# Optimization experiments

Measured on AMD Instinct MI355X. Metric: run time of the kernel, lower is better.

The kernel has to match this reference:

```python
"""Hybrid YOCO-style decoder trunk: stick-breaking self-attention layers, then sliding-window GQA layers with attention sinks that share one K/V.

Inputs:  x (BATCH, SEQ, D_MODEL) float32 plus learned parameters (see setup_inputs).
Output:  (BATCH, SEQ, D_MODEL) float32.

Layers 0..N_A-1 : x += StickBreakingAttn(RMSNorm(x)); x += SqReLU-MLP(RMSNorm(x))
shared K/V      : K, V = RMSNorm(x) @ W_kv + b_kv, from the stream after the last A layer (incl. its MLP)
Layers N_A..    : x += SWA-GQA-with-sinks(RMSNorm(x); shared K, V; T5 relative bias); x += SqReLU-MLP(RMSNorm(x))
final RMSNorm.
"""
import math
import jax, jax.numpy as jnp
from jax import lax

D_MODEL = 1024
BATCH = 8
SEQ = 4096
DEPTH = 4

N_A_LAYERS = DEPTH // 2
N_B_LAYERS = DEPTH - N_A_LAYERS

HEAD_DIM = 64
SB_HEADS = D_MODEL // HEAD_DIM
SWA_Q_HEADS = D_MODEL // HEAD_DIM
SWA_KV_HEADS = SWA_Q_HEADS // 8
SWA_GROUP = SWA_Q_HEADS // SWA_KV_HEADS
WINDOW = 128
BLOCK = 128
D_FF = 4 * D_MODEL
NUM_BUCKETS = 32
MAX_EXACT = NUM_BUCKETS // 2
MAX_DISTANCE = 128
EPS = 1e-5
NEG_INF = -1e30


def rmsnorm(x, g):
    xf = x.astype(jnp.float32)
    y = xf * lax.rsqrt(jnp.mean(xf * xf, axis=-1, keepdims=True) + EPS)
    return (y * g.astype(jnp.float32)).astype(x.dtype)


def sq_relu_mlp(x, w_up, w_down):
    u = jax.nn.relu(x @ w_up)
    return (u * u) @ w_down


def stick_breaking_attention(x, w_qkv, w_o):
    """A[t,s] = beta_ts * prod_{s<j<t}(1-beta_tj), beta = sigmoid(q.k/sqrt(d)), s < t only; o_t = sum_s A[t,s] v_s."""
    b, s_len, _ = x.shape
    nb = s_len // BLOCK
    scale = 1.0 / math.sqrt(HEAD_DIM)
    q, k, v = jnp.split(x @ w_qkv, 3, axis=-1)
    q = q.reshape(b, nb, BLOCK, SB_HEADS, HEAD_DIM).transpose(1, 0, 3, 2, 4)
    k = k.reshape(b, s_len, SB_HEADS, HEAD_DIM).transpose(0, 2, 1, 3)
    v = v.reshape(b, s_len, SB_HEADS, HEAD_DIM).transpose(0, 2, 1, 3)
    key_pos = jnp.arange(s_len)

    def one_block(args):
        q_blk, blk = args
        z = jnp.einsum('bhqd,bhkd->bhqk', q_blk, k, preferred_element_type=jnp.float32) * scale
        q_pos = blk * BLOCK + jnp.arange(BLOCK)
        causal = key_pos[None, :] < q_pos[:, None]
        log_1m = jnp.where(causal, jax.nn.log_sigmoid(-z), 0.0)
        after = lax.cumsum(log_1m, axis=3, reverse=True) - log_1m
        w = jnp.where(causal, jnp.exp(jax.nn.log_sigmoid(z) + after), 0.0)
        return jnp.einsum('bhqk,bhkd->bhqd', w.astype(v.dtype), v)

    o = lax.map(one_block, (q, jnp.arange(nb)))
    o = o.transpose(1, 0, 3, 2, 4).reshape(b, s_len, SB_HEADS * HEAD_DIM)
    return o @ w_o


def t5_bucket(n):
    """Causal T5 bucketing of distance n = t - s >= 0 into NUM_BUCKETS log-spaced buckets."""
    nf = jnp.maximum(n, 1).astype(jnp.float32)
    large = MAX_EXACT + (jnp.log(nf / MAX_EXACT) / math.log(MAX_DISTANCE / MAX_EXACT)
                         * (NUM_BUCKETS - MAX_EXACT)).astype(jnp.int32)
    large = jnp.minimum(large, NUM_BUCKETS - 1)
    return jnp.where(n < MAX_EXACT, n, large)


def band_distance():
    qi = jnp.arange(BLOCK)[:, None]
    kj = jnp.arange(2 * BLOCK)[None, :]
    return qi + BLOCK - kj


def relative_bias_band(rel_bias):
    bucket = t5_bucket(jnp.maximum(band_distance(), 0))
    bias = rel_bias.astype(jnp.float32)[bucket]
    return bias.transpose(2, 0, 1).reshape(SWA_KV_HEADS, SWA_GROUP, BLOCK, 2 * BLOCK)


def band_valid(nb):
    dist = band_distance()
    key_pos = jnp.arange(nb)[:, None, None] * BLOCK - BLOCK + jnp.arange(2 * BLOCK)[None, None, :]
    return (dist >= 0) & (dist < WINDOW) & (key_pos >= 0)


def to_band(t):
    """(B,S,G,dh) -> (B,nb,2*BLOCK,G,dh): keys of previous and current block for each query block."""
    b, s_len, g, dh = t.shape
    nb = s_len // BLOCK
    prev = jnp.pad(t, ((0, 0), (BLOCK, 0), (0, 0), (0, 0)))[:, :s_len].reshape(b, nb, BLOCK, g, dh)
    cur = t.reshape(b, nb, BLOCK, g, dh)
    return jnp.concatenate([prev, cur], axis=2)


def shared_kv(h, kv_norm, w_kv, b_kv):
    b, s_len, _ = h.shape
    kv = rmsnorm(h, kv_norm) @ w_kv + b_kv
    k, v = jnp.split(kv, 2, axis=-1)
    k = k.reshape(b, s_len, SWA_KV_HEADS, HEAD_DIM)
    v = v.reshape(b, s_len, SWA_KV_HEADS, HEAD_DIM)
    return to_band(k), to_band(v)


def swa_sink_attention(x, k_band, v_band, w_q, b_q, sinks, w_o, b_o, bias_band, valid):
    """Sliding-window GQA; softmax over window keys plus one learned sink logit per head."""
    b, s_len, _ = x.shape
    nb = s_len // BLOCK
    scale = 1.0 / math.sqrt(HEAD_DIM)
    q = (x @ w_q + b_q).reshape(b, nb, BLOCK, SWA_KV_HEADS, SWA_GROUP, HEAD_DIM)
    s = jnp.einsum('bnqgrd,bnkgd->bngrqk', q, k_band, preferred_element_type=jnp.float32) * scale
    s = s + bias_band[None, None]
    s = jnp.where(valid[None, :, None, None], s, NEG_INF)
    sink = jnp.broadcast_to(sinks.astype(jnp.float32).reshape(SWA_KV_HEADS, SWA_GROUP, 1, 1),
                            s.shape[:-1] + (1,))
    p = jax.nn.softmax(jnp.concatenate([s, sink], axis=-1), axis=-1)[..., :-1]
    o = jnp.einsum('bngrqk,bnkgd->bnqgrd', p.astype(v_band.dtype), v_band)
    return o.reshape(b, s_len, SWA_Q_HEADS * HEAD_DIM) @ w_o + b_o


def setup_inputs(seed: int = 0) -> dict:
    key = jax.random.key(seed)
    ks = jax.random.split(key, 20)
    f32 = jnp.float32

    def nrm(k, shape, fan_in):
        return jax.random.normal(k, shape, f32) * fan_in ** -0.5

    def gain(k, shape):
        return 1.0 + 0.02 * jax.random.normal(k, shape, f32)

    kv_width = 2 * SWA_KV_HEADS * HEAD_DIM
    return {
        "x": jax.random.normal(ks[0], (BATCH, SEQ, D_MODEL), f32),
        "a_norm": gain(ks[1], (N_A_LAYERS, D_MODEL)),
        "a_wqkv": nrm(ks[2], (N_A_LAYERS, D_MODEL, 3 * SB_HEADS * HEAD_DIM), D_MODEL),
        "a_wo": nrm(ks[3], (N_A_LAYERS, SB_HEADS * HEAD_DIM, D_MODEL), SB_HEADS * HEAD_DIM),
        "kv_norm": gain(ks[4], (D_MODEL,)),
        "w_kv": nrm(ks[5], (D_MODEL, kv_width), D_MODEL),
        "b_kv": 0.02 * jax.random.normal(ks[6], (kv_width,), f32),
        "b_norm": gain(ks[7], (N_B_LAYERS, D_MODEL)),
        "b_wq": nrm(ks[8], (N_B_LAYERS, D_MODEL, SWA_Q_HEADS * HEAD_DIM), D_MODEL),
        "b_bq": 0.02 * jax.random.normal(ks[9], (N_B_LAYERS, SWA_Q_HEADS * HEAD_DIM), f32),
        "b_sinks": 0.5 * jax.random.normal(ks[10], (N_B_LAYERS, SWA_Q_HEADS), f32),
        "b_wo": nrm(ks[11], (N_B_LAYERS, SWA_Q_HEADS * HEAD_DIM, D_MODEL), SWA_Q_HEADS * HEAD_DIM),
        "b_bo": 0.02 * jax.random.normal(ks[12], (N_B_LAYERS, D_MODEL), f32),
        "rel_bias": 0.5 * jax.random.normal(ks[13], (NUM_BUCKETS, SWA_Q_HEADS), f32),
        "mlp_norm": gain(ks[14], (DEPTH, D_MODEL)),
        "mlp_up": nrm(ks[15], (DEPTH, D_MODEL, D_FF), D_MODEL),
        "mlp_down": nrm(ks[16], (DEPTH, D_FF, D_MODEL), D_FF),
        "final_norm": gain(ks[17], (D_MODEL,)),
    }


def reference(x, a_norm, a_wqkv, a_wo, kv_norm, w_kv, b_kv, b_norm, b_wq, b_bq, b_sinks,
              b_wo, b_bo, rel_bias, mlp_norm, mlp_up, mlp_down, final_norm):
    nb = x.shape[1] // BLOCK
    bias_band = relative_bias_band(rel_bias)
    valid = band_valid(nb)
    h = x
    k_band = v_band = None
    for layer in range(DEPTH):
        if layer < N_A_LAYERS:
            h = h + stick_breaking_attention(rmsnorm(h, a_norm[layer]), a_wqkv[layer], a_wo[layer])
        else:
            j = layer - N_A_LAYERS
            if j == 0:
                k_band, v_band = shared_kv(h, kv_norm, w_kv, b_kv)
            h = h + swa_sink_attention(rmsnorm(h, b_norm[j]), k_band, v_band, b_wq[j], b_bq[j],
                                       b_sinks[j], b_wo[j], b_bo[j], bias_band, valid)
        h = h + sq_relu_mlp(rmsnorm(h, mlp_norm[layer]), mlp_up[layer], mlp_down[layer])
    return rmsnorm(h, final_norm)
```

## Files before the change

kernel.hip:

```cpp
#include <hip/hip_runtime.h>
#include <hip/hip_cooperative_groups.h>
#include <cstdio>
#include <cstdint>
namespace cg = cooperative_groups;
namespace pg8 {
#define PG8_LAS __attribute__((address_space(3)))
typedef unsigned short bf16_t;
typedef short bf16x8 __attribute__((ext_vector_type(8)));
typedef float f32x4 __attribute__((ext_vector_type(4)));
typedef unsigned u32x4 __attribute__((ext_vector_type(4)));
constexpr int BM = 256, BK = 64, HALF = 128, HTB = HALF * BK * 2  , STAGE_BYTES = 8 * HTB, NXCD = 8, WGM = 8;

__host__ __device__ __forceinline__ int lds_byte(int r, int c) { const int st = (r >> 4) * 2 + (c >> 5), rr = r & 15, cc = c & 31, ob = rr * 64 + cc * 2; return st * 1024 + (ob ^ (((ob >> 9) & 1) << 5)); }
__host__ __device__ __forceinline__ void stage_rc(int b, int& R, int& C) { const int st = b / 1024, sb = b % 1024, swz = sb ^ (((sb >> 9) & 1) << 5); R = (st >> 1) * 16 + swz / 64; C = (st & 1) * 32 + (swz % 64) / 2; }
__host__ __device__ __forceinline__ int perm32(int rho) { const int n = rho >> 4, i = rho & 15; return 8 * (i >> 2) + 4 * n + (i & 3); }

struct Unit { int pm, pn; };
struct Gemm { const bf16_t* A; const bf16_t* Bt; int M, N, K; };

struct StaticOrder {
    int nM, nN, nwg, G, c;
    __host__ __device__ void init(int M, int N, int G_, int c_) { nM = M / BM; nN = N / BM; nwg = nM * nN; G = G_; c = c_; }
    __host__ __device__ bool next(int i, Unit& u) const {
        const long L = (long)i * G + c; if (L >= nwg) return false;
// ... 110 lines not shown
        for (int bj = 0; bj < 2; ++bj)
#pragma unroll
            for (int n = 0; n < 2; ++n) bv[bj][n] = bias ? *(const f32x4*)(bias + col0 + bj * HALF + n * 16) : (f32x4){0.f, 0.f, 0.f, 0.f};
#pragma unroll
        for (int ai = 0; ai < 2; ++ai)
#pragma unroll
            for (int m = 0; m < 4; ++m) { const int row = row0 + ai * HALF + m * 16; const size_t off = (size_t)row * DM + col0; float s = 0.f;
#pragma unroll
                for (int bj = 0; bj < 2; ++bj)
#pragma unroll
                    for (int n = 0; n < 2; ++n) { const f32x4 bs = *(const f32x4*)(base + off + bj * HALF + n * 16); const f32x4 v = bs + acc[ai][bj][m][n] + bv[bj][n];
                        *(f32x4*)(out + off + bj * HALF + n * 16) = v; u32x2 w; w.x = cvt_pk_bf16(v[0], v[1]); w.y = cvt_pk_bf16(v[2], v[3]);
                        *(u32x2*)(hb + off + bj * HALF + n * 16) = w; s += (v[0] * v[0] + v[1] * v[1]) + (v[2] * v[2] + v[3] * v[3]); }
                s += __shfl_xor(s, 16); s += __shfl_xor(s, 32);
                if (fq == 0) atomicAdd(ssq_out + row, s);
                asm volatile("" ::: "memory"); }
    }
};

template <class Epi, class Sched, bool ALIGN_EPI = false, bool SP2 = false>
__device__ __forceinline__ void gemm_phase(PG8_LAS unsigned char* lds, const Gemm g, const Sched& S, const Epi& E) {
    int tid_l = threadIdx.x; asm volatile("" : "+v"(tid_l));
    const int tid = tid_l, wid = __builtin_amdgcn_readfirstlane(tid >> 6), lane = tid & 63, wr = wid >> 2, wc = wid & 3, fr = lane & 15, fq = lane >> 4;
    const int K = g.K, nt = K / BK;
    unsigned voffA[2], voffB[2];
#pragma unroll
    for (int i = 0; i < 2; ++i) { int R, C; stage_rc(tid * 16 + i * 8192, R, C); const int Rb = Epi::PERM ? ((R & ~31) + perm32(R & 31)) : R;
        voffA[i] = (unsigned)(R * K + C) * 2u; voffB[i] = (unsigned)(Rb * K + C) * 2u; }
    const size_t kstep = (size_t)(BK * 2);
    const size_t hstep = (size_t)HALF * K * 2;
    const size_t tstep = 2 * hstep;
    const unsigned ldsw = (unsigned)wid * 1024u;
    const int aoff = lds_byte(wr * 64 + fr, fq * 8), boff = lds_byte(wc * 32 + fr, fq * 8);
#define PG8_SA(b, h) (((b) * 2 + (h)) * HTB)
#define PG8_SB(b, h) ((4 + (b) * 2 + (h)) * HTB)
#define PG8_STAGE(bufoff, gbase, voff) do { _Pragma("unroll") for (int _i = 0; _i < 2; ++_i) \
        __builtin_amdgcn_global_load_lds((const unsigned*)((const char*)(gbase) + (voff)[_i]), (PG8_LAS unsigned*)(lds + (bufoff) + ldsw + _i * 8192), 16, 0, 0); } while (0)
#define PG8_LDA(dst, b, h) do { _Pragma("unroll") for (int m = 0; m < 4; ++m) _Pragma("unroll") for (int k = 0; k < 2; ++k) dst[m][k] = *(const PG8_LAS bf16x8*)(lds + PG8_SA(b, h) + aoff + m * 2048 + k * 1024); } while (0)
#define PG8_LDB(dst, b, h) do { _Pragma("unroll") for (int n = 0; n < 2; ++n) _Pragma("unroll") for (int k = 0; k < 2; ++k) dst[n][k] = *(const PG8_LAS bf16x8*)(lds + PG8_SB(b, h) + boff + n * 2048 + k * 1024); } while (0)
#define PG8_MMA(ai, bj, At, Bt) do { __builtin_amdgcn_s_setprio(1); _Pragma("unroll") for (int m = 0; m < 4; ++m) _Pragma("unroll") for (int n = 0; n < 2; ++n) _Pragma("unroll") for (int k = 0; k < 2; ++k) \
        acc[ai][bj][m][n] = __builtin_amdgcn_mfma_f32_16x16x32_bf16(Bt[n][k], At[m][k], acc[ai][bj][m][n], 0, 0, 0); __builtin_amdgcn_s_setprio(0); } while (0)
#define PG8_WAIT_V(n) asm volatile("s_waitcnt vmcnt(" #n ")" ::: "memory")
#define PG8_WAIT_L(n) asm volatile("s_waitcnt lgkmcnt(" #n ")" ::: "memory")
#define PG8_BAR __builtin_amdgcn_s_barrier()
#define PG8_SCHED __builtin_amdgcn_sched_barrier(0)
    Unit cur, nxt; int ui = 0;
    if (!S.next(0, cur)) return;
    f32x4 acc[2][2][4][2];
#pragma unroll
    for (int a = 0; a < 2; ++a)
#pragma unroll
        for (int b = 0; b < 2; ++b)
#pragma unroll
            for (int m = 0; m < 4; ++m)
#pragma unroll
                for (int n = 0; n < 2; ++n) acc[a][b][m][n] = (f32x4){0.f, 0.f, 0.f, 0.f};
    bf16x8 At[4][2], B0[2][2], B1[2][2];
    const char* cA = (const char*)g.A + (size_t)cur.pm * tstep; const char* cB = (const char*)g.Bt + (size_t)cur.pn * tstep;
    S.a_ready(cur);
    if constexpr (SP2) {
        PG8_STAGE(PG8_SB(0, 0), cB, voffB); PG8_STAGE(PG8_SB(0, 1), cB + hstep, voffB); PG8_STAGE(PG8_SA(0, 0), cA, voffA); PG8_STAGE(PG8_SA(0, 1), cA + hstep, voffA);
        if (wr == 1) PG8_BAR;
        PG8_WAIT_V(2); PG8_BAR;
        PG8_STAGE(PG8_SB(1, 0), cB + kstep, voffB); PG8_STAGE(PG8_SA(1, 0), cA + kstep, voffA); PG8_STAGE(PG8_SB(1, 1), cB + hstep + kstep, voffB);
        PG8_WAIT_V(6); PG8_BAR;
    } else {
        PG8_STAGE(PG8_SB(0, 0), cB, voffB); PG8_STAGE(PG8_SA(0, 0), cA, voffA); PG8_STAGE(PG8_SB(0, 1), cB + hstep, voffB); PG8_STAGE(PG8_SA(0, 1), cA + hstep, voffA);
        if (wr == 1) PG8_BAR;
        PG8_WAIT_V(4); PG8_BAR;
        PG8_STAGE(PG8_SB(1, 0), cB + kstep, voffB); PG8_STAGE(PG8_SA(1, 0), cA + kstep, voffA); PG8_STAGE(PG8_SB(1, 1), cB + hstep + kstep, voffB);
        PG8_WAIT_V(6); PG8_BAR;
    }
    for (;;) {
        const bool has_next = S.next(ui + 1, nxt);
        const char* nA = has_next ? (const char*)g.A + (size_t)nxt.pm * tstep : cA; const char* nB = has_next ? (const char*)g.Bt + (size_t)nxt.pn * tstep : cB;
        for (int t = 0; t < nt; t += 2) {
            const bool last = (t == nt - 2);
            const char* a1 = cA + (size_t)(t + 1) * kstep;
            const char* a2 = last ? nA : cA + (size_t)(t + 2) * kstep; const char* b2 = last ? nB : cB + (size_t)(t + 2) * kstep;
            const char* a3 = a2 + kstep; const char* b3 = b2 + kstep;
            if (last && has_next) S.a_ready(nxt);
            if constexpr (SP2) {
            PG8_LDB(B0, 0, 0); PG8_LDB(B1, 0, 1); PG8_SCHED; PG8_LDA(At, 0, 0); PG8_STAGE(PG8_SA(1, 1), a1 + hstep, voffA);
            PG8_WAIT_V(8); PG8_WAIT_L(0); PG8_BAR; PG8_MMA(0, 0, At, B0); PG8_MMA(0, 1, At, B1); PG8_BAR; PG8_SCHED;
            PG8_LDA(At, 0, 1); PG8_STAGE(PG8_SB(0, 0), b2, voffB); PG8_STAGE(PG8_SB(0, 1), b2 + hstep, voffB); PG8_STAGE(PG8_SA(0, 0), a2, voffA);
            PG8_WAIT_V(8); PG8_WAIT_L(0); PG8_BAR; PG8_MMA(1, 0, At, B0); PG8_MMA(1, 1, At, B1); PG8_BAR; PG8_SCHED;
            PG8_LDB(B0, 1, 0); PG8_LDB(B1, 1, 1); PG8_SCHED; PG8_LDA(At, 1, 0); PG8_STAGE(PG8_SA(0, 1), a2 + hstep, voffA);
            PG8_WAIT_V(8); PG8_WAIT_L(0); PG8_BAR; PG8_MMA(0, 0, At, B0); PG8_MMA(0, 1, At, B1); PG8_BAR; PG8_SCHED;
            PG8_LDA(At, 1, 1); PG8_STAGE(PG8_SB(1, 0), b3, voffB); PG8_STAGE(PG8_SB(1, 1), b3 + hstep, voffB); PG8_STAGE(PG8_SA(1, 0), a3, voffA);
            PG8_WAIT_V(8); PG8_WAIT_L(0); PG8_BAR; PG8_MMA(1, 0, At, B0); PG8_MMA(1, 1, At, B1); PG8_BAR; PG8_SCHED;
            } else {
            PG8_LDB(B0, 0, 0); PG8_SCHED; PG8_LDA(At, 0, 0); PG8_STAGE(PG8_SA(1, 1), a1 + hstep, voffA);
            PG8_WAIT_L(8); PG8_BAR; PG8_WAIT_L(0); PG8_MMA(0, 0, At, B0); PG8_BAR; PG8_SCHED;
            PG8_LDB(B1, 0, 1); PG8_STAGE(PG8_SB(0, 0), b2, voffB);
            PG8_BAR; PG8_WAIT_L(0); PG8_MMA(0, 1, At, B1); PG8_BAR;
            PG8_LDA(At, 0, 1); PG8_STAGE(PG8_SA(0, 0), a2, voffA);
            PG8_BAR; PG8_WAIT_L(0); PG8_MMA(1, 0, At, B0); PG8_BAR; PG8_SCHED;
            PG8_STAGE(PG8_SB(0, 1), b2 + hstep, voffB);
            PG8_WAIT_V(6); PG8_BAR; PG8_MMA(1, 1, At, B1); PG8_BAR;
            PG8_LDB(B0, 1, 0); PG8_SCHED; PG8_LDA(At, 1, 0); PG8_STAGE(PG8_SA(0, 1), a2 + hstep, voffA);
            PG8_WAIT_L(8); PG8_BAR; PG8_WAIT_L(0); PG8_MMA(0, 0, At, B0); PG8_BAR; PG8_SCHED;
            PG8_LDB(B1, 1, 1); PG8_STAGE(PG8_SB(1, 0), b3, voffB);
            PG8_BAR; PG8_WAIT_L(0); PG8_MMA(0, 1, At, B1); PG8_BAR;
            PG8_LDA(At, 1, 1); PG8_STAGE(PG8_SA(1, 0), a3, voffA);
            PG8_BAR; PG8_WAIT_L(0); PG8_MMA(1, 0, At, B0); PG8_BAR; PG8_SCHED;
            PG8_STAGE(PG8_SB(1, 1), b3 + hstep, voffB);
            PG8_WAIT_V(6); PG8_BAR; PG8_MMA(1, 1, At, B1); PG8_BAR;
            }
        }
        if constexpr (ALIGN_EPI) { if (wr == 0) PG8_BAR; }
        if constexpr (!Epi::AFTER_DRAIN) { E(acc, cur, wr, wc, fr, fq); S.done(cur); }
        if (!has_next) break;
#pragma unroll
        for (int a = 0; a < 2; ++a)
#pragma unroll
            for (int b = 0; b < 2; ++b)
#pragma unroll
                for (int m = 0; m < 4; ++m)
#pragma unroll
                    for (int n = 0; n < 2; ++n) acc[a][b][m][n] = (f32x4){0.f, 0.f, 0.f, 0.f};
        cur = nxt; cA = nA; cB = nB; ++ui;
        if constexpr (ALIGN_EPI) { if (wr == 1) PG8_BAR; }
    }
    PG8_WAIT_V(0);
    if constexpr (!ALIGN_EPI) { if (wr == 0) PG8_BAR; }
    PG8_BAR;
    if constexpr (Epi::AFTER_DRAIN) { E.fused(acc, cur, wr, wc, fr, fq, lds, wid, lane); S.done(cur); }
#undef PG8_SA
#undef PG8_SB
#undef PG8_STAGE
#undef PG8_LDA
#undef PG8_LDB
#undef PG8_MMA
#undef PG8_WAIT_V
#undef PG8_WAIT_L
#undef PG8_BAR
#undef PG8_SCHED
}
}

#define LAS __attribute__((address_space(3)))
typedef unsigned short bf16;
typedef unsigned v4u __attribute__((ext_vector_type(4)));
typedef unsigned v2u __attribute__((ext_vector_type(2)));
typedef float f32x4 __attribute__((ext_vector_type(4)));
typedef float f32x16 __attribute__((ext_vector_type(16)));
typedef short bf16x8 __attribute__((ext_vector_type(8)));
using pg8::cvt_pk_bf16;

constexpr int NWAVES = 8;
constexpr int BATCH = 8, SEQ = 4096, D = 1024, FF = 4096, M = BATCH * SEQ;
constexpr size_t MiB = 1u << 20;
constexpr size_t WS_SSQ = 0;
constexpr size_t WS_TAB = 1536 * 1024;
constexpr size_t WS_WA_QKV = 2 * MiB, WS_WA_O = 8 * MiB, WA_STRIDE = 8 * MiB;
constexpr size_t WS_WB_Q0 = 18 * MiB;
constexpr size_t WS_WB_Q1 = 21 * MiB;
constexpr size_t WS_WB_O = 23 * MiB;
constexpr size_t WS_WUP = 27 * MiB, WS_WDN = 35 * MiB, WM_STRIDE = 16 * MiB;
constexpr size_t WS_HB = 92 * MiB;
constexpr size_t WS_KSH = 156 * MiB, WS_VTSH = 164 * MiB;
constexpr size_t WS_BIG = 172 * MiB;
constexpr size_t WS_END = 428 * MiB;
constexpr int LDS_BYTES = 147456;

__device__ __forceinline__ float wave_sum(float v) {
#pragma unroll
    for (int o = 1; o < 64; o <<= 1) v += __shfl_xor(v, o);
    return v;
}
typedef float f32x2_t __attribute__((ext_vector_type(2))); typedef __bf16 bf16x2_t __attribute__((ext_vector_type(2)));
__device__ __forceinline__ unsigned pk2(float lo, float hi) { f32x2_t v = {lo, hi}; bf16x2_t b = __builtin_convertvector(v, bf16x2_t); return __builtin_bit_cast(unsigned, b); }

__device__ __forceinline__ void transpose_item(const float* W, const float* gain, int K, int N, bf16* WT, int row_off, LAS float* scr, int item, int lane) {
    const int nblk = N / 32, kb = item / nblk, nb = item % nblk, k0 = 64 * kb, n0 = 32 * nb;
#pragma unroll 8
    for (int i = 0; i < 32; ++i) { const int kk = 2 * i + (lane >> 5); const float g = gain ? gain[k0 + kk] : 1.0f; scr[kk * 33 + (lane & 31)] = W[(size_t)(k0 + kk) * N + n0 + (lane & 31)] * g; }
    asm volatile("s_waitcnt lgkmcnt(0)" ::: "memory");
    const int c = lane & 7;
#pragma unroll
    for (int j = 0; j < 4; ++j) { const int n = (lane >> 3) + 8 * j; const LAS float* s = scr + (8 * c) * 33 + n;
        v4u o; o.x = pk2(s[0 * 33], s[1 * 33]); o.y = pk2(s[2 * 33], s[3 * 33]); o.z = pk2(s[4 * 33], s[5 * 33]); o.w = pk2(s[6 * 33], s[7 * 33]);
        *(v4u*)(WT + (size_t)(row_off + n0 + n) * K + k0 + 8 * c) = o; }
    asm volatile("s_waitcnt lgkmcnt(0)" ::: "memory");
}

__device__ __forceinline__ int pi32(int m) { return (m & ~12) | ((m & 4) << 1) | ((m & 8) >> 1); }
#define MFMA32(a, b, c) __builtin_amdgcn_mfma_f32_32x32x16_bf16((a), (b), (c), 0, 0, 0)
constexpr float LOG2E = 1.4426950408889634f, LN2 = 0.6931471805599453f;

__device__ __forceinline__ void sb_attn_phase(const bf16* Q, const bf16* K, const bf16* VT, bf16* O, int gw, int ngw, int lane_in) {
    int lane = lane_in; asm volatile("" : "+v"(lane));
    const int ql = lane & 31, hi = lane >> 5, kperm = pi32(ql);
    for (int unit = gw; unit < BATCH * 16 * (SEQ / 32); unit += ngw) {
        const int qt = unit & 127, bh = unit >> 7, h = bh & 15, b = bh >> 4, q0 = qt * 32, t = q0 + ql;
        const size_t tok0 = (size_t)b * SEQ;
        const bf16* qp = Q + (tok0 + q0 + ql) * D + h * 64 + 8 * hi;
        bf16x8 qf[4];
#pragma unroll
        for (int kk = 0; kk < 4; ++kk) qf[kk] = *(const bf16x8*)(qp + 16 * kk);
        f32x16 o0, o1;
#pragma unroll
        for (int r = 0; r < 16; ++r) { o0[r] = 0.f; o1[r] = 0.f; }
        float carry = 0.f;
        const bf16* kbase = K + tok0 * D + h * 64 + 8 * hi;
        const bf16* vbase = VT + ((size_t)(b * D + h * 64 + ql)) * SEQ + 8 * hi;
        for (int jb = q0 >> 6; jb >= 0; --jb) {
            const int k0 = jb * 64;
            bf16x8 kf[2][4], vf[2][4];
#pragma unroll
            for (int hf = 0; hf < 2; ++hf)
#pragma unroll
                for (int kk = 0; kk < 4; ++kk) kf[hf][kk] = *(const bf16x8*)(kbase + (size_t)(k0 + 32 * hf + kperm) * D + 16 * kk);
#pragma unroll
            for (int dh = 0; dh < 2; ++dh)
#pragma unroll
                for (int c = 0; c < 4; ++c) vf[dh][c] = *(const bf16x8*)(vbase + (size_t)(32 * dh) * SEQ + k0 + 16 * c);
            f32x16 p0, p1;
#pragma unroll
            for (int r = 0; r < 16; ++r) { p0[r] = 0.f; p1[r] = 0.f; }
#pragma unroll
            for (int kk = 0; kk < 4; ++kk) { p0 = MFMA32(kf[0][kk], qf[kk], p0); p1 = MFMA32(kf[1][kk], qf[kk], p1); }
            float L[4][8], ls[4][8], cs[4], pcs[4];
#pragma unroll
            for (int c = 0; c < 4; ++c) { float acc = 0.f;
#pragma unroll
                for (int i = 0; i < 8; ++i) {
                    const float z = ((c < 2) ? p0[8 * (c & 1) + i] : p1[8 * (c & 1) + i]) * 0.125f;
                    const bool valid = (k0 + 16 * c + 8 * hi + i) < t;
                    const float e = __builtin_amdgcn_exp2f(-fabsf(z) * LOG2E);
                    const float sp = __builtin_amdgcn_logf(1.0f + e) * LN2;
                    L[c][i] = valid ? -(fmaxf(z, 0.f) + sp) : 0.f;
                    ls[c][i] = valid ? (fminf(z, 0.f) - sp) : -1e30f;
                    acc += L[c][i]; }
                cs[c] = acc; }
#pragma unroll
            for (int c = 0; c < 4; ++c) pcs[c] = __shfl_xor(cs[c], 32);
            float run = carry;
            bf16x8 wf[4];
#pragma unroll
            for (int c = 3; c >= 0; --c) {
                float r_ = run + (hi == 0 ? pcs[c] : 0.f);
                float w[8];
#pragma unroll
                for (int i = 7; i >= 0; --i) { w[i] = __builtin_amdgcn_exp2f((ls[c][i] + r_) * LOG2E); r_ += L[c][i]; }
                v4u pk; pk.x = pk2(w[0], w[1]); pk.y = pk2(w[2], w[3]); pk.z = pk2(w[4], w[5]); pk.w = pk2(w[6], w[7]);
                wf[c] = __builtin_bit_cast(bf16x8, pk);
                run += cs[c] + pcs[c]; }
            carry = run;
#pragma unroll
            for (int c = 0; c < 4; ++c) { o0 = MFMA32(vf[0][c], wf[c], o0); o1 = MFMA32(vf[1][c], wf[c], o1); }
            if (__all(carry < -104.0f)) break;
        }
        bf16* op = O + (tok0 + q0 + ql) * D + h * 64 + 4 * hi;
#pragma unroll
        for (int g = 0; g < 4; ++g) {
            v2u a; a.x = pk2(o0[4 * g], o0[4 * g + 1]); a.y = pk2(o0[4 * g + 2], o0[4 * g + 3]); *(v2u*)(op + 8 * g) = a;
            v2u c; c.x = pk2(o1[4 * g], o1[4 * g + 1]); c.y = pk2(o1[4 * g + 2], o1[4 * g + 3]); *(v2u*)(op + 32 + 8 * g) = c; }
    }
}

__device__ __forceinline__ void swa_attn_phase(const bf16* Q, const bf16* Ksh, const bf16* VTsh, bf16* O, const float* sinks, const LAS float* tab, int gw, int ngw, int lane_in) {
    int lane = lane_in; asm volatile("" : "+v"(lane));
    const int ql = lane & 31, hi = lane >> 5, kperm = pi32(ql);
    for (int unit = gw; unit < BATCH * 16 * (SEQ / 32); unit += ngw) {
        const int qt = unit & 127, bh = unit >> 7, qh = bh & 15, b = bh >> 4, kvh = qh >> 3, q0 = qt * 32, t = q0 + ql;
        const size_t tok0 = (size_t)b * SEQ;
        const bf16* qp = Q + (tok0 + q0 + ql) * D + qh * 64 + 8 * hi;
        bf16x8 qf[4];
#pragma unroll
        for (int kk = 0; kk < 4; ++kk) qf[kk] = *(const bf16x8*)(qp + 16 * kk);
        const float sink = sinks[qh];
        const LAS float* tb = tab + qh * 128;
        f32x16 p[5];
        float mx = sink;
#pragma unroll
        for (int j = 0; j < 5; ++j) {
            const int k0 = q0 - 128 + 32 * j;
#pragma unroll
            for (int r = 0; r < 16; ++r) p[j][r] = 0.f;
            if (k0 >= 0) {
                const bf16* kp = Ksh + (tok0 + k0 + kperm) * 128 + kvh * 64 + 8 * hi;
#pragma unroll
                for (int kk = 0; kk < 4; ++kk) { const bf16x8 kf = *(const bf16x8*)(kp + 16 * kk); p[j] = MFMA32(kf, qf[kk], p[j]); }
            }
#pragma unroll
            for (int r = 0; r < 16; ++r) {
                const int dist = t - (k0 + 16 * (r >> 3) + 8 * hi + (r & 7));
                const bool valid = (k0 >= 0) && dist >= 0 && dist < 128;
                const float s = valid ? (p[j][r] * 0.125f + tb[dist & 127]) : -1e30f;
                p[j][r] = s; mx = fmaxf(mx, s); }
        }
        mx = fmaxf(mx, __shfl_xor(mx, 32));
        float sum = 0.f;
        bf16x8 pf[5][2];
#pragma unroll
        for (int j = 0; j < 5; ++j) {
            float e[16];
#pragma unroll
            for (int r = 0; r < 16; ++r) { e[r] = __builtin_amdgcn_exp2f((p[j][r] - mx) * LOG2E); sum += e[r]; }
#pragma unroll
            for (int a = 0; a < 2; ++a) { v4u pk; pk.x = pk2(e[8 * a], e[8 * a + 1]); pk.y = pk2(e[8 * a + 2], e[8 * a + 3]); pk.z = pk2(e[8 * a + 4], e[8 * a + 5]); pk.w = pk2(e[8 * a + 6], e[8 * a + 7]);
                pf[j][a] = __builtin_bit_cast(bf16x8, pk); }
        }
        sum += __shfl_xor(sum, 32);
        sum += __builtin_amdgcn_exp2f((sink - mx) * LOG2E);
        const float inv = 1.0f / sum;
        f32x16 o0, o1;
#pragma unroll
        for (int r = 0; r < 16; ++r) { o0[r] = 0.f; o1[r] = 0.f; }
        const bf16* vbase = VTsh + ((size_t)(b * 128 + kvh * 64 + ql)) * SEQ + 8 * hi;
#pragma unroll
        for (int j = 0; j < 5; ++j) {
            const int k0 = q0 - 128 + 32 * j;
            if (k0 >= 0) {
#pragma unroll
                for (int a = 0; a < 2; ++a) {
                    const bf16x8 v0 = *(const bf16x8*)(vbase + k0 + 16 * a);
                    const bf16x8 v1 = *(const bf16x8*)(vbase + (size_t)32 * SEQ + k0 + 16 * a);
                    o0 = MFMA32(v0, pf[j][a], o0); o1 = MFMA32(v1, pf[j][a], o1); }
            }
        }
        bf16* op = O + (tok0 + q0 + ql) * D + qh * 64 + 4 * hi;
#pragma unroll
        for (int g = 0; g < 4; ++g) {
            v2u a; a.x = pk2(o0[4 * g] * inv, o0[4 * g + 1] * inv); a.y = pk2(o0[4 * g + 2] * inv, o0[4 * g + 3] * inv); *(v2u*)(op + 8 * g) = a;
            v2u c; c.x = pk2(o1[4 * g] * inv, o1[4 * g + 1] * inv); c.y = pk2(o1[4 * g + 2] * inv, o1[4 * g + 3] * inv); *(v2u*)(op + 32 + 8 * g) = c; }
    }
}


__device__ __forceinline__ float bf2f(bf16 v) { return __uint_as_float((unsigned)v << 16); }
__device__ __forceinline__ void sb_attn_naive(const bf16* Q, const bf16* K, const bf16* VT, bf16* O, int gtid_in, int gthreads) {
    int gtid = gtid_in; asm volatile("" : "+v"(gtid));
    for (int idx = gtid; idx < BATCH * 16 * SEQ; idx += gthreads) {
        const int t = idx & 4095, bh = idx >> 12, h = bh & 15, b = bh >> 4;
        const size_t tok0 = (size_t)b * SEQ;
        float o[64]; const bf16* q = Q + (tok0 + t) * D + h * 64;
#pragma unroll
        for (int d = 0; d < 64; ++d) o[d] = 0.f;
        float carry = 0.f;
        for (int s = t - 1; s >= 0; --s) {
            float z = 0.f;
#pragma unroll
            for (int d = 0; d < 64; ++d) z += bf2f(q[d]) * bf2f(K[(tok0 + s) * D + h * 64 + d]);
            z *= 0.125f;
            const float sp = __builtin_amdgcn_logf(1.0f + __builtin_amdgcn_exp2f(-fabsf(z) * 1.4426950408889634f)) * 0.6931471805599453f;
            const float w = __builtin_amdgcn_exp2f((fminf(z, 0.f) - sp + carry) * 1.4426950408889634f);
            carry += -(fmaxf(z, 0.f) + sp);
#pragma unroll
            for (int d = 0; d < 64; ++d) o[d] += w * bf2f(VT[((size_t)(b * D + h * 64 + d)) * SEQ + s]);
            if (carry < -104.f) break;
        }
#pragma unroll
        for (int d = 0; d < 64; ++d) O[(tok0 + t) * D + h * 64 + d] = pg8::bf1(o[d]);
    }
}
__device__ __forceinline__ void swa_attn_naive(const bf16* Q, const bf16* Ksh, const bf16* VTsh, bf16* O, const float* sinks, const float* tabg, int gtid_in, int gthreads) {
    int gtid = gtid_in; asm volatile("" : "+v"(gtid));
    for (int idx = gtid; idx < BATCH * 16 * SEQ; idx += gthreads) {
        const int t = idx & 4095, bh = idx >> 12, qh = bh & 15, b = bh >> 4, kvh = qh >> 3;
        const size_t tok0 = (size_t)b * SEQ;
        float o[64]; const bf16* q = Q + (tok0 + t) * D + qh * 64;
#pragma unroll
        for (int d = 0; d < 64; ++d) o[d] = 0.f;
        const float sink = sinks[qh];
        float mx = sink, sum = 0.f;
        const int s_lo = t - 127 > 0 ? t - 127 : 0;
        for (int s = s_lo; s <= t; ++s) {
            float z = 0.f;
#pragma unroll
            for (int d = 0; d < 64; ++d) z += bf2f(q[d]) * bf2f(Ksh[(tok0 + s) * 128 + kvh * 64 + d]);
            z = z * 0.125f + tabg[qh * 128 + (t - s)];
            const float nm = fmaxf(mx, z), sc = __builtin_amdgcn_exp2f((mx - nm) * 1.4426950408889634f), e = __builtin_amdgcn_exp2f((z - nm) * 1.4426950408889634f);
            sum = sum * sc + e; mx = nm;
#pragma unroll
            for (int d = 0; d < 64; ++d) o[d] = o[d] * sc + e * bf2f(VTsh[((size_t)(b * 128 + kvh * 64 + d)) * SEQ + s]);
        }
        sum += __builtin_amdgcn_exp2f((sink - mx) * 1.4426950408889634f);
        const float inv = 1.0f / sum;
#pragma unroll
        for (int d = 0; d < 64; ++d) O[(tok0 + t) * D + qh * 64 + d] = pg8::bf1(o[d] * inv);
    }
}
#ifndef ONLY
#define ONLY -1
#endif
#define PH(n) (ONLY < 0 || ONLY == (n))
struct Args { const float* in[18]; float* out; unsigned char* ws; };

__global__ void __launch_bounds__(NWAVES * 64, 2) yoco_fwd(Args args) {
    extern __shared__ __attribute__((aligned(16))) unsigned char lds_raw[];
    cg::grid_group grid = cg::this_grid();
    LAS unsigned char* lds = (LAS unsigned char*)lds_raw;
    const int tid = threadIdx.x, lane = tid & 63, wave = __builtin_amdgcn_readfirstlane(tid >> 6);
    const int G = gridDim.x, bx = blockIdx.x;
    const int vcu = (G % 8 == 0) ? (bx % 8) * (G / 8) + bx / 8 : bx;
    const int gw = vcu * NWAVES + wave, NGW = G * NWAVES;
    volatile LAS unsigned long long* slots = (volatile LAS unsigned long long*)(lds + 131072 + 2048);
    if (tid == 0) {
#pragma unroll
        for (int i = 0; i < 18; ++i) slots[i] = (unsigned long long)args.in[i];
        slots[18] = (unsigned long long)args.out; slots[19] = (unsigned long long)args.ws;
    }
    __syncthreads();
#define GP(i) ((const float*)(((unsigned long long)(unsigned)__builtin_amdgcn_readfirstlane((unsigned)(slots[i] >> 32)) << 32) | (unsigned long long)(unsigned)__builtin_amdgcn_readfirstlane((unsigned)slots[i])))
#define P_x GP(0)
#define P_a_norm GP(1)
#define P_a_wqkv GP(2)
#define P_a_wo GP(3)
#define P_kv_norm GP(4)
#define P_w_kv GP(5)
#define P_b_kv GP(6)
#define P_b_norm GP(7)
#define P_b_wq GP(8)
#define P_b_bq GP(9)
#define P_b_sinks GP(10)
#define P_b_wo GP(11)
#define P_b_bo GP(12)
#define P_rel_bias GP(13)
#define P_mlp_norm GP(14)
#define P_mlp_up GP(15)
#define P_mlp_down GP(16)
#define P_final_norm GP(17)
#define P_out ((float*)GP(18))
#define P_ws ((unsigned char*)GP(19))
#define P_ssq ((float*)(P_ws + WS_SSQ))
#define P_tabg ((float*)(P_ws + WS_TAB))
#define P_HB ((bf16*)(P_ws + WS_HB))
#define P_KSH ((bf16*)(P_ws + WS_KSH))
#define P_VTSH ((bf16*)(P_ws + WS_VTSH))
#define P_U ((bf16*)(P_ws + WS_BIG))
#define P_Qb ((bf16*)(P_ws + WS_BIG))
#define P_Kb ((bf16*)(P_ws + WS_BIG + 64 * MiB))
#define P_VTb ((bf16*)(P_ws + WS_BIG + 128 * MiB))
#define P_Ob ((bf16*)(P_ws + WS_BIG + 192 * MiB))

    if (PH(0)) {
        LAS float* scr = (LAS float*)(lds + wave * 16384);
        constexpr int I_QKV = (D / 64) * (3 * D / 32), I_DD = (D / 64) * (D / 32), I_KV = (D / 64) * (256 / 32), I_UP = (D / 64) * (FF / 32), I_DN = (FF / 64) * (D / 32);
        constexpr int NITEMS = 2 * (I_QKV + I_DD) + (I_DD + I_KV) + I_DD + 2 * I_DD + 4 * (I_UP + I_DN);
        for (int it = gw; it < NITEMS; it += NGW) {
            int r = it; bool done = false;
#pragma unroll
            for (int l = 0; l < 2; ++l) {
                if (!done && r < I_QKV) { transpose_item(P_a_wqkv + (size_t)l * D * 3 * D, P_a_norm + l * D, D, 3 * D, (bf16*)(P_ws + WS_WA_QKV + l * WA_STRIDE), 0, scr, r, lane); done = true; } if (!done) r -= I_QKV;
                if (!done && r < I_DD) { transpose_item(P_a_wo + (size_t)l * D * D, nullptr, D, D, (bf16*)(P_ws + WS_WA_O + l * WA_STRIDE), 0, scr, r, lane); done = true; } if (!done) r -= I_DD;
            }
            if (!done && r < I_DD) { transpose_item(P_b_wq, P_b_norm, D, D, (bf16*)(P_ws + WS_WB_Q0), 0, scr, r, lane); done = true; } if (!done) r -= I_DD;
            if (!done && r < I_KV) { transpose_item(P_w_kv, P_kv_norm, D, 256, (bf16*)(P_ws + WS_WB_Q0), 1024, scr, r, lane); done = true; } if (!done) r -= I_KV;
            if (!done && r < I_DD) { transpose_item(P_b_wq + (size_t)D * D, P_b_norm + D, D, D, (bf16*)(P_ws + WS_WB_Q1), 0, scr, r, lane); done = true; } if (!done) r -= I_DD;
#pragma unroll
            for (int j = 0; j < 2; ++j) { if (!done && r < I_DD) { transpose_item(P_b_wo + (size_t)j * D * D, nullptr, D, D, (bf16*)(P_ws + WS_WB_O + j * 2 * MiB), 0, scr, r, lane); done = true; } if (!done) r -= I_DD; }
#pragma unroll
            for (int l = 0; l < 4; ++l) {
                if (!done && r < I_UP) { transpose_item(P_mlp_up + (size_t)l * D * FF, P_mlp_norm + l * D, D, FF, (bf16*)(P_ws + WS_WUP + l * WM_STRIDE), 0, scr, r, lane); done = true; } if (!done) r -= I_UP;
                if (!done && r < I_DN) { transpose_item(P_mlp_down + (size_t)l * FF * D, nullptr, FF, D, (bf16*)(P_ws + WS_WDN + l * WM_STRIDE), 0, scr, r, lane); done = true; } if (!done) r -= I_DN;
            }
        }
        for (int m = gw; m < M; m += NGW) {
            const f32x4* xr = (const f32x4*)(P_x + (size_t)m * D) + lane; float s = 0.f;
            unsigned long long* o8 = (unsigned long long*)(P_HB + (size_t)m * D) + lane;
#pragma unroll
            for (int j = 0; j < 4; ++j) { const f32x4 v = xr[64 * j]; s += (v.x * v.x + v.y * v.y) + (v.z * v.z + v.w * v.w);
                o8[64 * j] = (unsigned long long)pk2(v.x, v.y) | ((unsigned long long)pk2(v.z, v.w) << 32); }
            s = wave_sum(s);
            if (lane == 0) P_ssq[m] = s;
        }
        for (int i = bx * (NWAVES * 64) + tid; i < 8 * M; i += G * NWAVES * 64) P_ssq[M + i] = 0.f;
        for (int i = bx * (NWAVES * 64) + tid; i < 16 * 128; i += G * NWAVES * 64) {
            const int h = i >> 7, n = i & 127;
            int bucket = n;
            if (n >= 16) { const int lg = 16 + (int)(logf((float)n / 16.0f) / 2.0794415416798357f * 16.0f); bucket = lg < 31 ? lg : 31; }
            P_tabg[i] = P_rel_bias[bucket * 16 + h];
        }
    }
    grid.sync();

    for (int layer = 0; layer < 4; ++layer) {
        const float* ssq_in = P_ssq + (size_t)(2 * layer) * M;
        float* ssq_mid = P_ssq + (size_t)(2 * layer + 1) * M;
        float* ssq_out = P_ssq + (size_t)(2 * layer + 2) * M;
        const float* resid_in = layer == 0 ? P_x : P_out;
        if (layer < 2) {
            if (PH(1)) { pg8::Gemm g{P_HB, (const bf16*)(P_ws + WS_WA_QKV + layer * WA_STRIDE), M, 3 * D, D}; pg8::StaticOrder S; S.init(M, 3 * D, G, bx);
              pg8::EpiQKV E{P_Qb, P_Kb, P_VTb, ssq_in};
              pg8::gemm_phase<pg8::EpiQKV, pg8::StaticOrder, true, true>(lds, g, S, E); }
            grid.sync();
#ifdef NAIVE_SB
            if (PH(2)) sb_attn_naive(P_Qb, P_Kb, P_VTb, P_Ob, bx * 512 + tid, G * 512);
#else
            if (PH(2)) sb_attn_phase(P_Qb, P_Kb, P_VTb, P_Ob, gw, NGW, lane);
#endif
            grid.sync();
            if (PH(3)) { pg8::Gemm g{P_Ob, (const bf16*)(P_ws + WS_WA_O + layer * WA_STRIDE), M, D, D}; pg8::StaticOrder S; S.init(M, D, G, bx);
              pg8::EpiResid E{resid_in, P_out, P_HB, nullptr, ssq_mid};
              pg8::gemm_phase<pg8::EpiResid, pg8::StaticOrder, true, true>(lds, g, S, E); }
            grid.sync();
        } else {
            const int j = layer - 2;
            if (PH(4)) { if (j == 0) { pg8::Gemm g{P_HB, (const bf16*)(P_ws + WS_WB_Q0), M, 1280, D}; pg8::StaticOrder S; S.init(M, 1280, G, bx);
              pg8::EpiQB<true> E{P_Qb, P_KSH, P_VTSH, P_b_bq, P_b_kv, ssq_in};
              pg8::gemm_phase<pg8::EpiQB<true>, pg8::StaticOrder, true, true>(lds, g, S, E); }
            else { pg8::Gemm g{P_HB, (const bf16*)(P_ws + WS_WB_Q1), M, D, D}; pg8::StaticOrder S; S.init(M, D, G, bx);
              pg8::EpiQB<false> E{P_Qb, P_KSH, P_VTSH, P_b_bq + D, P_b_kv, ssq_in};
              pg8::gemm_phase<pg8::EpiQB<false>, pg8::StaticOrder, true, true>(lds, g, S, E); } }
            { LAS float* tab = (LAS float*)lds; for (int i = tid; i < 16 * 128; i += NWAVES * 64) tab[i] = P_tabg[i]; }
            grid.sync();
#ifdef NAIVE_SWA
            if (PH(5)) swa_attn_naive(P_Qb, P_KSH, P_VTSH, P_Ob, P_b_sinks + j * 16, P_tabg, bx * 512 + tid, G * 512);
#else
            if (PH(5)) swa_attn_phase(P_Qb, P_KSH, P_VTSH, P_Ob, P_b_sinks + j * 16, (const LAS float*)lds, gw, NGW, lane);
#endif
            grid.sync();
            if (PH(3)) { pg8::Gemm g{P_Ob, (const bf16*)(P_ws + WS_WB_O + j * 2 * MiB), M, D, D}; pg8::StaticOrder S; S.init(M, D, G, bx);
              pg8::EpiResid E{resid_in, P_out, P_HB, P_b_bo + j * D, ssq_mid};
              pg8::gemm_phase<pg8::EpiResid, pg8::StaticOrder, true, true>(lds, g, S, E); }
            grid.sync();
        }
        if (PH(6)) { pg8::Gemm g{P_HB, (const bf16*)(P_ws + WS_WUP + layer * WM_STRIDE), M, FF, D}; pg8::StaticOrder S; S.init(M, FF, G, bx);
          pg8::EpiUp E{P_U, ssq_mid};
          pg8::gemm_phase<pg8::EpiUp, pg8::StaticOrder, true, true>(lds, g, S, E); }
        grid.sync();
        if (PH(7)) { pg8::Gemm g{P_U, (const bf16*)(P_ws + WS_WDN + layer * WM_STRIDE), M, D, FF}; pg8::StaticOrder S; S.init(M, D, G, bx);
          pg8::EpiResid E{P_out, P_out, P_HB, nullptr, ssq_out};
          pg8::gemm_phase<pg8::EpiResid, pg8::StaticOrder, true, true>(lds, g, S, E); }
        grid.sync();
    }
    if (PH(8)) {
        const float* ssq_fin = P_ssq + (size_t)8 * M;
        f32x4 gv[4];
#pragma unroll
        for (int j = 0; j < 4; ++j) gv[j] = ((const f32x4*)P_final_norm)[lane + 64 * j];
        for (int m = gw; m < M; m += NGW) {
            f32x4* xr = (f32x4*)(P_out + (size_t)m * D) + lane; const float rs = pg8::rstd_of(ssq_fin[m]);
#pragma unroll
            for (int j = 0; j < 4; ++j) { f32x4 v = xr[64 * j]; v = v * rs * gv[j]; xr[64 * j] = v; }
        }
    }
}

extern "C" void kernel_launch(void* const* d_in, const int* in_sizes, int n_in, void* d_out, int out_size, void* d_ws, size_t ws_size, hipStream_t stream) {
    static int grid = 0;
    if (grid == 0) {
        if (n_in != 18 || out_size != M * D || ws_size < WS_END) { fprintf(stderr, "kernel_launch: unexpected shapes (n_in %d, out %d, ws %zu)\n", n_in, out_size, ws_size); grid = -1; return; }
        int dev = 0, cus = 0, per_cu = 0;
        hipGetDevice(&dev);
        hipDeviceGetAttribute(&cus, hipDeviceAttributeMultiprocessorCount, dev);
        if (hipFuncSetAttribute((const void*)yoco_fwd, hipFuncAttributeMaxDynamicSharedMemorySize, LDS_BYTES) != hipSuccess) { fprintf(stderr, "kernel_launch: hipFuncSetAttribute failed\n"); grid = -1; return; }
        if (hipOccupancyMaxActiveBlocksPerMultiprocessor(&per_cu, (const void*)yoco_fwd, NWAVES * 64, LDS_BYTES) != hipSuccess || per_cu < 1) { fprintf(stderr, "kernel_launch: occupancy query failed (%d)\n", per_cu); per_cu = 1; }
        (void)hipGetLastError();
        grid = cus * per_cu;
        fprintf(stderr, "kernel_launch: grid %d (cus %d x %d)\n", grid, cus, per_cu);
    }
    if (grid < 0) return;
    Args a{};
    for (int i = 0; i < 18; ++i) a.in[i] = (const float*)d_in[i];
    a.out = (float*)d_out; a.ws = (unsigned char*)d_ws;
    void* kargs[] = {&a};
    hipError_t e = hipLaunchCooperativeKernel((const void*)yoco_fwd, dim3(grid), dim3(NWAVES * 64), kargs, LDS_BYTES, stream);
    if (e != hipSuccess) fprintf(stderr, "kernel_launch: cooperative launch failed: %s (grid %d)\n", hipGetErrorString(e), grid);
}
```

Measured before the change: 4.706 ms.

## Replace cooperative grid.sync with hierarchical per-XCD atomic barrier

Swaps the cooperative-groups grid.sync calls between phases for a custom two-level barrier. Blocks first count arrivals within their XCD, then one leader per XCD arrives at a top-level counter, all using agent-scope atomics. The aim is to cut cross-die contention and the latency of each grid-wide barrier. It adds spin-with-timeout logic that carries correctness risk, plus REP_* and EXTRA_SYNC macros for timing experiments that default to off.

```diff
diff --git a/kernel.hip b/kernel.hip
--- a/kernel.hip
+++ b/kernel.hip
@@ -286,6 +286,7 @@
 constexpr int BATCH = 8, SEQ = 4096, D = 1024, FF = 4096, M = BATCH * SEQ;
 constexpr size_t MiB = 1u << 20;
 constexpr size_t WS_SSQ = 0;
+constexpr size_t WS_BAR = 1280 * 1024;
 constexpr size_t WS_TAB = 1536 * 1024;
 constexpr size_t WS_WA_QKV = 2 * MiB, WS_WA_O = 8 * MiB, WA_STRIDE = 8 * MiB;
 constexpr size_t WS_WB_Q0 = 18 * MiB;
@@ -517,6 +518,86 @@
         for (int d = 0; d < 64; ++d) O[(tok0 + t) * D + qh * 64 + d] = pg8::bf1(o[d] * inv);
     }
 }
+#define XB_TMO      128
+#define XB_XCNT(j)  (256  + 64 * (j))
+#define XB_XSUB(j)  (1280 + 64 * (j))
+#define XB_XGEN(j)  (2304 + 64 * (j))
+#define XB_TOP      3328
+#define XB_TOPGEN   3392
+#define XCD_BAR_WORDS 3456
+#define XB_SPIN_CAP (1u << 18)
+
+__device__ __forceinline__ unsigned xb_ld(unsigned* p)              { return __hip_atomic_load(p, __ATOMIC_RELAXED, __HIP_MEMORY_SCOPE_AGENT); }
+__device__ __forceinline__ unsigned xb_add(unsigned* p, unsigned v) { return __hip_atomic_fetch_add(p, v, __ATOMIC_RELAXED, __HIP_MEMORY_SCOPE_AGENT); }
+__device__ __forceinline__ unsigned xb_xcc_id() { return (unsigned)__builtin_amdgcn_s_getreg((3 << 11) | 20) & 0xFu; }
+#define XB_SPIN(cond, bar) do { unsigned _sp = 0; while (cond) { __builtin_amdgcn_s_sleep(1); \
+    if ((++_sp & 255u) == 0u) { if (xb_ld(&(bar)[XB_TMO])) break; if (_sp > XB_SPIN_CAP) { atomicAdd(&(bar)[XB_TMO], 1u); break; } } } } while (0)
+
+struct XcdBarrier {
+    unsigned* bar; unsigned x;
+    volatile LAS unsigned* st;
+};
+
+__device__ __forceinline__ XcdBarrier xcd_barrier_post(unsigned* bar, volatile LAS unsigned* st) {
+    XcdBarrier b; b.bar = bar; b.x = xb_xcc_id(); b.st = st;
+    if (threadIdx.x == 0) (void)xb_add(&bar[XB_XCNT(b.x)], 1u);
+    return b;
+}
+__device__ __forceinline__ void xcd_barrier_complete(unsigned* bar, unsigned x, unsigned& nloc, unsigned& nx) {
+    const unsigned G = gridDim.x * gridDim.y * gridDim.z;
+    unsigned sum, cnt, mine, sp = 0u;
+    for (;;) {
+        sum = 0u; cnt = 0u; mine = 0u;
+#pragma unroll
+        for (unsigned j = 0; j < 16; ++j) { const unsigned c = xb_ld(&bar[XB_XCNT(j)]); sum += c; cnt += (c > 0u) ? 1u : 0u; mine = (j == x) ? c : mine; }
+        if (sum == G) break;
+        __builtin_amdgcn_s_sleep(1);
+        if ((++sp & 255u) == 0u) { if (xb_ld(&bar[XB_TMO])) break; if (sp > XB_SPIN_CAP) { atomicAdd(&bar[XB_TMO], 1u); break; } }
+    }
+    nloc = mine > 0u ? mine : 1u; nx = cnt > 0u ? cnt : 1u;
+}
+
+__device__ __forceinline__ void xcd_barrier(const XcdBarrier& b) {
+    asm volatile("s_waitcnt vmcnt(0)" ::: "memory");
+    __syncthreads();
+    if (threadIdx.x == 0) {
+        unsigned* bar = b.bar;
+        __builtin_amdgcn_s_waitcnt(0);
+        unsigned nloc = b.st[0], nx = b.st[1];
+        if (nloc == 0u) { xcd_barrier_complete(bar, b.x, nloc, nx); b.st[0] = nloc; b.st[1] = nx; }
+        const unsigned old = xb_add(&bar[XB_XSUB(b.x)], 1u);
+        const unsigned gen = old / nloc;
+        if (old + 1u == (gen + 1u) * nloc) {
+            __builtin_amdgcn_fence(__ATOMIC_RELEASE, "agent");
+            asm volatile("s_waitcnt vmcnt(0)" ::: "memory");
+            const unsigned og = xb_add(&bar[XB_TOP], 1u);
+            const unsigned tg = og / nx;
+            if (og + 1u == (tg + 1u) * nx) xb_add(&bar[XB_TOPGEN], 1u);
+            else XB_SPIN(xb_ld(&bar[XB_TOPGEN]) == tg, bar);
+            __builtin_amdgcn_fence(__ATOMIC_ACQUIRE, "agent");
+            xb_add(&bar[XB_XGEN(b.x)], 1u);
+            asm volatile("s_waitcnt vmcnt(0)" ::: "memory");
+        } else {
+            XB_SPIN(xb_ld(&bar[XB_XGEN(b.x)]) == gen, bar);
+            __builtin_amdgcn_fence(__ATOMIC_ACQUIRE, "agent");
+            asm volatile("s_waitcnt vmcnt(0)" ::: "memory");
+        }
+    }
+    __syncthreads();
+}
+
+#ifndef REP_SB
+#define REP_SB 1
+#endif
+#ifndef REP_SWA
+#define REP_SWA 1
+#endif
+#ifndef REP_UP
+#define REP_UP 1
+#endif
+#ifndef EXTRA_SYNC
+#define EXTRA_SYNC 0
+#endif
 #ifndef ONLY
 #define ONLY -1
 #endif
@@ -602,6 +683,7 @@
             if (lane == 0) P_ssq[m] = s;
         }
         for (int i = bx * (NWAVES * 64) + tid; i < 8 * M; i += G * NWAVES * 64) P_ssq[M + i] = 0.f;
+        if (bx == 0) for (int i = tid; i < XCD_BAR_WORDS; i += NWAVES * 64) ((unsigned*)(P_ws + WS_BAR))[i] = 0u;
         for (int i = bx * (NWAVES * 64) + tid; i < 16 * 128; i += G * NWAVES * 64) {
             const int h = i >> 7, n = i & 127;
             int bucket = n;
@@ -610,6 +692,11 @@
         }
     }
     grid.sync();
+    volatile LAS unsigned* bst = (volatile LAS unsigned*)(lds + 131072 + 1024);
+    if (tid < 2) bst[tid] = 0u;
+    __syncthreads();
+    XcdBarrier xbar = xcd_barrier_post((unsigned*)(P_ws + WS_BAR), bst);
+#define GRID_BAR() xcd_barrier(xbar)
 
     for (int layer = 0; layer < 4; ++layer) {
         const float* ssq_in = P_ssq + (size_t)(2 * layer) * M;
@@ -620,17 +707,17 @@
             if (PH(1)) { pg8::Gemm g{P_HB, (const bf16*)(P_ws + WS_WA_QKV + layer * WA_STRIDE), M, 3 * D, D}; pg8::StaticOrder S; S.init(M, 3 * D, G, bx);
               pg8::EpiQKV E{P_Qb, P_Kb, P_VTb, ssq_in};
               pg8::gemm_phase<pg8::EpiQKV, pg8::StaticOrder, true, true>(lds, g, S, E); }
-            grid.sync();
+            GRID_BAR();
 #ifdef NAIVE_SB
             if (PH(2)) sb_attn_naive(P_Qb, P_Kb, P_VTb, P_Ob, bx * 512 + tid, G * 512);
 #else
-            if (PH(2)) sb_attn_phase(P_Qb, P_Kb, P_VTb, P_Ob, gw, NGW, lane);
+            for (int rep = 0; rep < REP_SB; ++rep) if (PH(2)) sb_attn_phase(P_Qb, P_Kb, P_VTb, P_Ob, gw, NGW, lane);
 #endif
-            grid.sync();
+            GRID_BAR();
             if (PH(3)) { pg8::Gemm g{P_Ob, (const bf16*)(P_ws + WS_WA_O + layer * WA_STRIDE), M, D, D}; pg8::StaticOrder S; S.init(M, D, G, bx);
               pg8::EpiResid E{resid_in, P_out, P_HB, nullptr, ssq_mid};
               pg8::gemm_phase<pg8::EpiResid, pg8::StaticOrder, true, true>(lds, g, S, E); }
-            grid.sync();
+            GRID_BAR();
         } else {
             const int j = layer - 2;
             if (PH(4)) { if (j == 0) { pg8::Gemm g{P_HB, (const bf16*)(P_ws + WS_WB_Q0), M, 1280, D}; pg8::StaticOrder S; S.init(M, 1280, G, bx);
@@ -640,26 +727,27 @@
               pg8::EpiQB<false> E{P_Qb, P_KSH, P_VTSH, P_b_bq + D, P_b_kv, ssq_in};
               pg8::gemm_phase<pg8::EpiQB<false>, pg8::StaticOrder, true, true>(lds, g, S, E); } }
             { LAS float* tab = (LAS float*)lds; for (int i = tid; i < 16 * 128; i += NWAVES * 64) tab[i] = P_tabg[i]; }
-            grid.sync();
+            GRID_BAR();
 #ifdef NAIVE_SWA
             if (PH(5)) swa_attn_naive(P_Qb, P_KSH, P_VTSH, P_Ob, P_b_sinks + j * 16, P_tabg, bx * 512 + tid, G * 512);
 #else
-            if (PH(5)) swa_attn_phase(P_Qb, P_KSH, P_VTSH, P_Ob, P_b_sinks + j * 16, (const LAS float*)lds, gw, NGW, lane);
+            for (int rep = 0; rep < REP_SWA; ++rep) if (PH(5)) swa_attn_phase(P_Qb, P_KSH, P_VTSH, P_Ob, P_b_sinks + j * 16, (const LAS float*)lds, gw, NGW, lane);
 #endif
-            grid.sync();
+            GRID_BAR();
             if (PH(3)) { pg8::Gemm g{P_Ob, (const bf16*)(P_ws + WS_WB_O + j * 2 * MiB), M, D, D}; pg8::StaticOrder S; S.init(M, D, G, bx);
               pg8::EpiResid E{resid_in, P_out, P_HB, P_b_bo + j * D, ssq_mid};
               pg8::gemm_phase<pg8::EpiResid, pg8::StaticOrder, true, true>(lds, g, S, E); }
-            grid.sync();
-        }
-        if (PH(6)) { pg8::Gemm g{P_HB, (const bf16*)(P_ws + WS_WUP + layer * WM_STRIDE), M, FF, D}; pg8::StaticOrder S; S.init(M, FF, G, bx);
+            GRID_BAR();
+        }
+        for (int rep = 0; rep < REP_UP; ++rep) if (PH(6)) { pg8::Gemm g{P_HB, (const bf16*)(P_ws + WS_WUP + layer * WM_STRIDE), M, FF, D}; pg8::StaticOrder S; S.init(M, FF, G, bx);
           pg8::EpiUp E{P_U, ssq_mid};
           pg8::gemm_phase<pg8::EpiUp, pg8::StaticOrder, true, true>(lds, g, S, E); }
-        grid.sync();
+        for (int rep = 0; rep < EXTRA_SYNC; ++rep) GRID_BAR();
+        GRID_BAR();
         if (PH(7)) { pg8::Gemm g{P_U, (const bf16*)(P_ws + WS_WDN + layer * WM_STRIDE), M, D, FF}; pg8::StaticOrder S; S.init(M, D, G, bx);
           pg8::EpiResid E{P_out, P_out, P_HB, nullptr, ssq_out};
           pg8::gemm_phase<pg8::EpiResid, pg8::StaticOrder, true, true>(lds, g, S, E); }
-        grid.sync();
+        GRID_BAR();
     }
     if (PH(8)) {
         const float* ssq_fin = P_ssq + (size_t)8 * M;
```

After: 4.323 ms. 1.09x faster.
